# Kernel tuning notes

Hardware: AMD Instinct MI355X
Metric: run time of the kernel (lower is better)

Reference implementation:

```python
"""Four-layer hybrid bidirectional encoder trunk with interleaved token mixers.

Layer i uses mixer (i mod 3): A = windowed GQA (+-128) with per-head sink logit and ALiBi,
B = dense GQA with 2-D axial rotary positions over the token grid, C = LongNet-style
dilated sliding-window GQA (three (window, dilation) head groups merged by their softmax
denominators, with ALiBi). Every mixer is a Mamba-style widened branch: one combined input
projection yields q | k | v | gate columns, the attention output is multiplied by SiLU(gate)
and sent through one output projection. Pre-RMSNorm before each sub-layer, per-head QK RMSNorm
inside every attention. No separate channel mixer.

Inputs: x (BATCH, SEQ, D_MODEL) float32 plus per-layer parameters.
Output: (BATCH, SEQ, D_MODEL).
"""
import jax, jax.numpy as jnp
from jax import lax
import numpy as np

D_MODEL = 1024
BATCH = 1
SEQ = 16384
DEPTH = 4

HEAD_DIM = 64
N_MIXERS = 3
NORM_EPS = 1e-6
GRID_W = 64
A_HEADS = 16
A_KV = 4
A_G = A_HEADS // A_KV
A_WINDOW = 128
A_BLOCK = 128
B_HEADS = 16
B_KV = 4
B_G = B_HEADS // B_KV
B_BLOCK = 128
ROPE_THETA = 10000.0
C_GROUPS = ((128, 1), (512, 4), (2048, 16))
C_NGROUPS = len(C_GROUPS)
C_HEADS_PER_GROUP = 8
C_KV = 2
C_G = C_HEADS_PER_GROUP // C_KV
C_HEADS = C_NGROUPS * C_HEADS_PER_GROUP
C_BLOCK = max(w // d // 2 for w, d in C_GROUPS)

A_QW = A_HEADS * HEAD_DIM
A_KVW = A_KV * HEAD_DIM
A_OUT = A_QW
B_QW = B_HEADS * HEAD_DIM
B_KVW = B_KV * HEAD_DIM
B_OUT = B_QW
C_QW = C_HEADS * HEAD_DIM
C_KVW = C_NGROUPS * C_KV * HEAD_DIM
C_OUT = C_HEADS_PER_GROUP * HEAD_DIM
IN_WIDTH = (A_QW + 2 * A_KVW + A_OUT, B_QW + 2 * B_KVW + B_OUT, C_QW + 2 * C_KVW + C_OUT)
OUT_WIDTH = (A_OUT, B_OUT, C_OUT)


def rms_norm(x, gain):
    xf = x.astype(jnp.float32)
    y = xf * lax.rsqrt(jnp.mean(xf * xf, axis=-1, keepdims=True) + NORM_EPS)
    return (y * gain.astype(jnp.float32)).astype(x.dtype)


def alibi_slopes(n):
    return jnp.asarray(2.0 ** (-8.0 * np.arange(1, n + 1) / n), dtype=jnp.float32)


def banded_attention(q, k, v, half, block, slopes, dist_scale, sink, length):
    """Bidirectional local attention |u - u'| <= half, in banded blocks.
    q: (N, L, KV, G, Dh); k, v: (N, L, KV, Dh); L multiple of block, block >= half.
    slopes: (KV, G); ALiBi bias -slope * dist_scale * |u - u'|; sink: (KV, G) or None.
    Keys at positions >= length are masked. Returns out (N, L, KV, G, Dh) and
    log softmax denominator (N, L, KV, G) in float32."""
    n, L, kvh, g, dh = q.shape
    nb = L // block
    qb = q.reshape(n, nb, block, kvh, g, dh).astype(jnp.float32)

    def windows(t):
        tp = jnp.pad(t, ((0, 0), (block, block), (0, 0), (0, 0))).reshape(n, nb + 2, block, kvh, dh)
        return jnp.concatenate([tp[:, :-2], tp[:, 1:-1], tp[:, 2:]], axis=2).astype(jnp.float32)

    kw, vw = windows(k), windows(v)
    s = jnp.einsum("nbqkgd,nbckd->nbkgqc", qb, kw) * (dh ** -0.5)
    a = jnp.arange(block)[:, None]
    c = jnp.arange(3 * block)[None, :]
    rel = c - block - a
    kpos = jnp.arange(nb)[:, None, None] * block - block + c
    valid = (jnp.abs(rel) <= half) & (((kpos >= 0) & (kpos < length)) | (rel == 0))
    bias = -(slopes * dist_scale)[:, :, None, None] * jnp.abs(rel).astype(jnp.float32)
    s = jnp.where(valid[None, :, None, None], s + bias, -jnp.inf)
    m = jnp.max(s, axis=-1, keepdims=True)
    if sink is not None:
        sk = sink.astype(jnp.float32)[:, :, None, None]
        m = jnp.maximum(m, sk)
    p = jnp.exp(s - m)
    den = jnp.sum(p, axis=-1, keepdims=True)
    if sink is not None:
        den = den + jnp.exp(sk - m)
    o = jnp.einsum("nbkgqc,nbckd->nbqkgd", p / den, vw).reshape(n, L, kvh, g, dh)
    lse = jnp.moveaxis((m + jnp.log(den))[..., 0], 4, 2).reshape(n, L, kvh, g)
    return o.astype(q.dtype), lse


def mixer_a(h, w_in, q_gain, k_gain, sink, w_out):
    """Windowed (+-A_WINDOW) GQA with per-head sink logit, QK-norm, ALiBi, SiLU gate."""
    B, S, _ = h.shape
    q, k, v, gate = jnp.split(h @ w_in, [A_QW, A_QW + A_KVW, A_QW + 2 * A_KVW], axis=-1)
    q = rms_norm(q.reshape(B, S, A_KV, A_G, HEAD_DIM), q_gain)
    k = rms_norm(k.reshape(B, S, A_KV, HEAD_DIM), k_gain)
    v = v.reshape(B, S, A_KV, HEAD_DIM)
    slopes = alibi_slopes(A_HEADS).reshape(A_KV, A_G)
    o, _ = banded_attention(q, k, v, A_WINDOW, A_BLOCK, slopes, 1.0, sink.reshape(A_KV, A_G), S)
    return (o.reshape(B, S, A_OUT) * jax.nn.silu(gate)) @ w_out


def axial_rope_tables(S):
    rows = S // GRID_W
    row = jnp.repeat(jnp.arange(rows), GRID_W).astype(jnp.float32)
    col = jnp.tile(jnp.arange(GRID_W), rows).astype(jnp.float32)
    axis_dim = HEAD_DIM // 2
    freqs = 1.0 / (ROPE_THETA ** (jnp.arange(0, axis_dim, 2, dtype=jnp.float32) / axis_dim))
    ang = jnp.concatenate([row[:, None] * freqs, col[:, None] * freqs], axis=-1)
    return jnp.cos(ang), jnp.sin(ang)


def apply_rope(x, cos, sin):
    xf = x.astype(jnp.float32).reshape(*x.shape[:-1], HEAD_DIM // 2, 2)
    x1, x2 = xf[..., 0], xf[..., 1]
    out = jnp.stack([x1 * cos - x2 * sin, x1 * sin + x2 * cos], axis=-1)
    return out.reshape(x.shape).astype(x.dtype)


def dense_block_attention(q, k, v):
    """Bidirectional full GQA, swept in B_BLOCK-query blocks. q: (B,S,KV,G,Dh); k,v: (B,S,KV,Dh)."""
    B, S, kvh, g, dh = q.shape
    nb = S // B_BLOCK
    qb = jnp.moveaxis(q.reshape(B, nb, B_BLOCK, kvh, g, dh), 1, 0)
    kf, vf = k.astype(jnp.float32), v.astype(jnp.float32)

    def one_block(qblk):
        s = jnp.einsum("bqkgd,bskd->bkgqs", qblk.astype(jnp.float32), kf) * (dh ** -0.5)
        return jnp.einsum("bkgqs,bskd->bqkgd", jax.nn.softmax(s, axis=-1), vf)

    o = lax.map(one_block, qb)
    return jnp.moveaxis(o, 0, 1).reshape(B, S, kvh, g, dh).astype(q.dtype)


def mixer_b(h, w_in, q_gain, k_gain, w_out):
    """Dense GQA with QK RMSNorm and 2-D axial rotary positions, SiLU gate."""
    B, S, _ = h.shape
    q, k, v, gate = jnp.split(h @ w_in, [B_QW, B_QW + B_KVW, B_QW + 2 * B_KVW], axis=-1)
    q = rms_norm(q.reshape(B, S, B_KV, B_G, HEAD_DIM), q_gain)
    k = rms_norm(k.reshape(B, S, B_KV, HEAD_DIM), k_gain)
    v = v.reshape(B, S, B_KV, HEAD_DIM)
    cos, sin = axial_rope_tables(S)
    q = apply_rope(q, cos[None, :, None, None, :], sin[None, :, None, None, :])
    k = apply_rope(k, cos[None, :, None, :], sin[None, :, None, :])
    o = dense_block_attention(q, k, v)
    return (o.reshape(B, S, B_OUT) * jax.nn.silu(gate)) @ w_out


def to_strided(t, dil, L, Lp):
    B = t.shape[0]
    rest = t.shape[2:]
    t = jnp.moveaxis(t.reshape(B, L, dil, *rest), 2, 1).reshape(B * dil, L, *rest)
    return jnp.pad(t, ((0, 0), (0, Lp - L)) + ((0, 0),) * len(rest))


def from_strided(t, B, dil, L):
    rest = t.shape[2:]
    t = t[:, :L].reshape(B, dil, L, *rest)
    return jnp.moveaxis(t, 1, 2).reshape(B, L * dil, *rest)


def mixer_c(h, w_in, q_gain, k_gain, w_out):
    """LongNet-style dilated sliding-window GQA, groups merged by softmax denominators, SiLU gate."""
    B, S, _ = h.shape
    q, k, v, gate = jnp.split(h @ w_in, [C_QW, C_QW + C_KVW, C_QW + 2 * C_KVW], axis=-1)
    q = rms_norm(q.reshape(B, S, C_NGROUPS, C_KV, C_G, HEAD_DIM), q_gain)
    k = rms_norm(k.reshape(B, S, C_NGROUPS, C_KV, HEAD_DIM), k_gain)
    v = v.reshape(B, S, C_NGROUPS, C_KV, HEAD_DIM)
    slopes = alibi_slopes(C_HEADS).reshape(C_NGROUPS, C_KV, C_G)
    outs, lses = [], []
    for gi, (window, dil) in enumerate(C_GROUPS):
        half = window // dil // 2
        L = S // dil
        Lp = -(-L // C_BLOCK) * C_BLOCK
        qg = to_strided(q[:, :, gi], dil, L, Lp)
        kg = to_strided(k[:, :, gi], dil, L, Lp)
        vg = to_strided(v[:, :, gi], dil, L, Lp)
        o, lse = banded_attention(qg, kg, vg, half, C_BLOCK, slopes[gi], float(dil), None, L)
        outs.append(from_strided(o, B, dil, L))
        lses.append(from_strided(lse, B, dil, L))
    w = jax.nn.softmax(jnp.stack(lses, axis=0), axis=0)
    o = jnp.sum(w[..., None] * jnp.stack(outs, axis=0).astype(jnp.float32), axis=0).astype(h.dtype)
    return (o.reshape(B, S, C_OUT) * jax.nn.silu(gate)) @ w_out


def setup_inputs(seed: int = 0) -> dict:
    key = jax.random.key(seed)
    keys = jax.random.split(key, 1 + 6 * DEPTH)
    out = {"x": jax.random.normal(keys[0], (BATCH, SEQ, D_MODEL), jnp.float32)}
    for i in range(DEPTH):
        kind = i % N_MIXERS
        k = keys[1 + 6 * i: 7 + 6 * i]
        in_w, out_w = IN_WIDTH[kind], OUT_WIDTH[kind]
        out[f"l{i}_norm"] = 1.0 + 0.02 * jax.random.normal(k[0], (D_MODEL,), jnp.float32)
        out[f"l{i}_w_in"] = jax.random.normal(k[1], (D_MODEL, in_w), jnp.float32) * D_MODEL ** -0.5
        out[f"l{i}_q_gain"] = 1.0 + 0.02 * jax.random.normal(k[2], (HEAD_DIM,), jnp.float32)
        out[f"l{i}_k_gain"] = 1.0 + 0.02 * jax.random.normal(k[3], (HEAD_DIM,), jnp.float32)
        if kind == 0:
            out[f"l{i}_sink"] = 0.5 * jax.random.normal(k[4], (A_HEADS,), jnp.float32)
        out[f"l{i}_w_out"] = jax.random.normal(k[5], (out_w, D_MODEL), jnp.float32) * out_w ** -0.5
    return out


def reference(x, l0_norm, l0_w_in, l0_q_gain, l0_k_gain, l0_sink, l0_w_out,
              l1_norm, l1_w_in, l1_q_gain, l1_k_gain, l1_w_out,
              l2_norm, l2_w_in, l2_q_gain, l2_k_gain, l2_w_out,
              l3_norm, l3_w_in, l3_q_gain, l3_k_gain, l3_sink, l3_w_out):
    mixers = (mixer_a, mixer_b, mixer_c)
    layers = (
        (l0_norm, (l0_w_in, l0_q_gain, l0_k_gain, l0_sink, l0_w_out)),
        (l1_norm, (l1_w_in, l1_q_gain, l1_k_gain, l1_w_out)),
        (l2_norm, (l2_w_in, l2_q_gain, l2_k_gain, l2_w_out)),
        (l3_norm, (l3_w_in, l3_q_gain, l3_k_gain, l3_sink, l3_w_out)),
    )
    for i in range(DEPTH):
        norm, params = layers[i]
        x = x + mixers[i % N_MIXERS](rms_norm(x, norm), *params)
    return x
```

## Files before the change

kernel.hip:

```cpp
#include <hip/hip_runtime.h>
#include <hip/hip_cooperative_groups.h>
#include <cstdio>
#ifndef PROBE_P3
#define PROBE_P3 0
#endif
#ifndef PROBE_P1
#define PROBE_P1 0
#endif
#ifndef PROBE_B
#define PROBE_B 0
#endif
#ifndef PROBE_AC
#define PROBE_AC 0
#endif
namespace cg = cooperative_groups;

typedef unsigned short bf16_t;
typedef short bf16x8 __attribute__((ext_vector_type(8)));
typedef float f32x16 __attribute__((ext_vector_type(16)));
typedef float f32x4 __attribute__((ext_vector_type(4)));
typedef float f32x2 __attribute__((ext_vector_type(2)));
typedef unsigned u32x4 __attribute__((ext_vector_type(4)));
typedef unsigned u32x2 __attribute__((ext_vector_type(2)));
typedef __bf16 bf2_t __attribute__((ext_vector_type(2)));
// ... 70 lines not shown
      u32x2 w8;
      w8.x = (unsigned)cvt4_fp8(32.f * tile[(kc + 0) * 65 + nn], 32.f * tile[(kc + 1) * 65 + nn], 32.f * tile[(kc + 2) * 65 + nn], 32.f * tile[(kc + 3) * 65 + nn]);
      w8.y = (unsigned)cvt4_fp8(32.f * tile[(kc + 4) * 65 + nn], 32.f * tile[(kc + 5) * 65 + nn], 32.f * tile[(kc + 6) * 65 + nn], 32.f * tile[(kc + 7) * 65 + nn]);
      *(u32x2*)(j.dst8 + (size_t)(j.n0 + nn) * 1024 + j.k0 + kc) = w8;
    } else {
      *(u32x4*)(j.dst + (size_t)(j.n0 + nn) * j.K + j.k0 + kc) = w;
    }
  }
  __syncthreads();
}

DI void phase0(const Params& p, char* lds) {
  int tid_ = threadIdx.x; asm volatile("" : "+v"(tid_));
  const int tid = tid_, G = gridDim.x, lane = tid & 63, wid = tid >> 6;
  float* tile = (float*)lds;
  int cum[9]; cum[0] = 0;
#pragma unroll
  for (int l = 0; l < 4; ++l) { const int kind = l % 3; cum[2 * l + 1] = cum[2 * l] + 16 * (nin_of(kind) / 64); cum[2 * l + 2] = cum[2 * l + 1] + (outw_of(kind) / 64) * 16; }
  const int total = cum[8];
  if ((int)blockIdx.x < total) {
    float va[16], vb[16];
    TJob ja = tj_decode(p, blockIdx.x, cum), jb{};
    tj_load(ja, va, tid);
    for (int job = blockIdx.x; job < total; job += 2 * G) {
      const bool hb = job + G < total, hc = job + 2 * G < total;
      if (hb) { jb = tj_decode(p, job + G, cum); tj_load(jb, vb, tid); }
      tj_store(ja, va, tile, tid);
      if (hc) { ja = tj_decode(p, job + 2 * G, cum); tj_load(ja, va, tid); }
      if (hb) tj_store(jb, vb, tile, tid);
    }
  }
  for (int r0 = blockIdx.x * 4 + wid; r0 < S; r0 += G * 16) {
    f32x4 v[4][4];
#pragma unroll
    for (int q = 0; q < 4; ++q) {
      const int r = r0 + q * G * 4;
      if (r < S) {
#pragma unroll
        for (int i = 0; i < 4; ++i) v[q][i] = *(const f32x4*)(p.x + (size_t)r * DM + i * 256 + lane * 4);
      }
    }
#pragma unroll
    for (int q = 0; q < 4; ++q) {
      const int r = r0 + q * G * 4;
      if (r < S) {
        float ss = 0.f;
#pragma unroll
        for (int i = 0; i < 4; ++i) {
          const f32x4 x4 = v[q][i];
          ss += x4.x * x4.x + x4.y * x4.y + x4.z * x4.z + x4.w * x4.w;
          u32x2 w; w.x = pk_bf16(x4.x, x4.y); w.y = pk_bf16(x4.z, x4.w);
          *(u32x2*)(p.xb + (size_t)r * DM + i * 256 + lane * 4) = w;
        }
#pragma unroll
        for (int o = 32; o >= 1; o >>= 1) ss += __shfl_xor(ss, o);
        if (lane == 0) p.rs[r] = ss;
        else if (lane < 4) p.rs[lane * S + r] = 0.f;
      }
    }
  }
  for (int gt = blockIdx.x * 256 + tid; gt < 320 * 16; gt += G * 256) {
    const int n = gt >> 4, m = gt & 15, nn = n < 256 ? n : n - 256;
    const double b = sqrt(sqrt(10.0));
    double pw = 1.0;
    for (int i = 0; i < m; ++i) pw *= b;
    const float freq = 1.0f / (float)pw;
    const float ang = (float)nn * freq;
    const double a = (double)ang;
    const double kq = rint(a * 0.15915494309189535);
    double r = fma(-kq, 6.283185307179586, a);
    r = fma(-kq, 2.4492935982947064e-16, r);
    const double r2 = r * r;
    double c = 1.0, s = r, tc = 1.0, ts = r;
    for (int q = 1; q <= 14; ++q) {
      tc *= -r2 / (double)((2 * q - 1) * (2 * q)); c += tc;
      ts *= -r2 / (double)((2 * q) * (2 * q + 1)); s += ts;
    }
    f32x2 o; o.x = (float)c; o.y = (float)s;
    p.rope[gt] = o;
  }
}

typedef int v8i __attribute__((ext_vector_type(8)));
#define MFMA8(a, b, c, bfmt) __builtin_amdgcn_mfma_scale_f32_32x32x64_f8f6f4((a), (b), (c), 0, (bfmt), 0, 0, 0, 0)
#define MFMA4(a, b, c) __builtin_amdgcn_mfma_scale_f32_32x32x64_f8f6f4((a), (b), (c), 4, 4, 0, 123, 0, 127)
DI v8i widen4(u32x4 a) { typedef int i4 __attribute__((ext_vector_type(4))); const i4 b = __builtin_bit_cast(i4, a); return __builtin_shufflevector(b, b, 0, 1, 2, 3, -1, -1, -1, -1); }
DI int off8(int row, int c) { return row * 64 + ((c ^ ((row >> 2) & 3)) << 4); }
DI v8i ld32(const char* p0, const char* p1) {
  const u32x4 a = *(const u32x4*)p0, b = *(const u32x4*)p1;
  v8i r; r[0] = a.x; r[1] = a.y; r[2] = a.z; r[3] = a.w; r[4] = b.x; r[5] = b.y; r[6] = b.z; r[7] = b.w; return r;
}

template <bool F8>
DI void gemm_tile(const bf16_t* __restrict__ A, const bf16_t* __restrict__ B, int K, int f0, int t0, char* lds, f32x16 (&acc)[2][2]) {
  int tid_ = threadIdx.x; asm volatile("" : "+v"(tid_));
  const int tid = tid_, lane = tid & 63, wid = tid >> 6, wm = wid >> 1, wn = wid & 1, l32 = lane & 31, h = lane >> 5;
  const int r0 = tid >> 3, c = tid & 7;
#pragma unroll
  for (int i = 0; i < 2; ++i)
#pragma unroll
    for (int j = 0; j < 2; ++j)
#pragma unroll
      for (int r = 0; r < 16; ++r) acc[i][j][r] = 0.f;
  const bf16_t* ag = A + (size_t)(f0 + r0) * K + c * 8;
  const bf16_t* bg = B + (size_t)(t0 + r0) * K + c * 8;
  const int nk = K >> 6;
  u32x4 R0[8], R1[8];
  auto gload = [&](u32x4 (&R)[8], int kt) {
#pragma unroll
    for (int i = 0; i < 4; ++i) { R[i] = *(const u32x4*)(ag + (size_t)(32 * i) * K + kt * 64); R[4 + i] = *(const u32x4*)(bg + (size_t)(32 * i) * K + kt * 64); }
  };
  auto lstore = [&](const u32x4 (&R)[8], int buf) {
    char* d = lds + buf * 32768;
#pragma unroll
    for (int i = 0; i < 4; ++i) { const int off = lds_off(r0 + 32 * i, c); *(u32x4*)(d + off) = R[i]; *(u32x4*)(d + 16384 + off) = R[4 + i]; }
  };
  auto step = [&](int kt, u32x4 (&Ra)[8], const u32x4 (&Rb)[8]) {
    if (kt + 2 < nk) gload(Ra, kt + 2);
    __builtin_amdgcn_sched_barrier(0);
    const char* a = lds + (kt & 1) * 32768;
    const char* b = a + 16384;
    if constexpr (F8) {
#pragma unroll
      for (int ks = 0; ks < 2; ++ks) {
        v8i a8[2], b8[2];
#pragma unroll
        for (int i = 0; i < 2; ++i) {
          a8[i] = ld32(a + lds_off(wm * 64 + i * 32 + l32, 4 * ks + 2 * h), a + lds_off(wm * 64 + i * 32 + l32, 4 * ks + 2 * h + 1));
          b8[i] = ld32(b + lds_off(wn * 64 + i * 32 + l32, 4 * ks + 2 * h), b + lds_off(wn * 64 + i * 32 + l32, 4 * ks + 2 * h + 1));
        }
        __builtin_amdgcn_sched_barrier(0);
#pragma unroll
        for (int i = 0; i < 2; ++i)
#pragma unroll
          for (int j = 0; j < 2; ++j) acc[i][j] = MFMA8(a8[i], b8[j], acc[i][j], 0);
        __builtin_amdgcn_sched_barrier(0);
      }
      if (kt + 1 < nk) lstore(Rb, (kt + 1) & 1);
      __syncthreads();
      return;
    }
    bf16x8 af[2][2], bf[2][2];
#pragma unroll
    for (int i = 0; i < 2; ++i) { af[0][i] = *(const bf16x8*)(a + lds_off(wm * 64 + i * 32 + l32, h)); bf[0][i] = *(const bf16x8*)(b + lds_off(wn * 64 + i * 32 + l32, h)); }
#pragma unroll
    for (int kk = 0; kk < 4; ++kk) {
      if (kk < 3) {
#pragma unroll
        for (int i = 0; i < 2; ++i) { af[(kk + 1) & 1][i] = *(const bf16x8*)(a + lds_off(wm * 64 + i * 32 + l32, 2 * (kk + 1) + h)); bf[(kk + 1) & 1][i] = *(const bf16x8*)(b + lds_off(wn * 64 + i * 32 + l32, 2 * (kk + 1) + h)); }
      }
      __builtin_amdgcn_sched_barrier(0);
#pragma unroll
      for (int i = 0; i < 2; ++i)
#pragma unroll
        for (int j = 0; j < 2; ++j) acc[i][j] = MFMA32(af[kk & 1][i], bf[kk & 1][j], acc[i][j]);
      __builtin_amdgcn_sched_barrier(0);
    }
    if (kt + 1 < nk) lstore(Rb, (kt + 1) & 1);
    __syncthreads();
  };
  gload(R0, 0);
  gload(R1, 1);
  __syncthreads();
  lstore(R0, 0);
  __syncthreads();
#pragma unroll 1
  for (int kt = 0; kt < nk; kt += 2) { step(kt, R0, R1); step(kt + 1, R1, R0); }
}

DI void phase_inproj(const Params& p, int l, char* lds) {
  const int kind = l % 3, NIN = nin_of(kind), NF = NIN / 128, QW = qw_of(kind), KVW = kvw_of(kind), OW = outw_of(kind);
  const int nqh = QW / 64, nkh = KVW / 64;
  int tid_ = threadIdx.x; asm volatile("" : "+v"(tid_));
  const int tid = tid_, lane = tid & 63, wid = tid >> 6, wm = wid >> 1, wn = wid & 1, l32 = lane & 31, h = lane >> 5;
  const float* rs = p.rs + l * S;
  const int ntiles = NF * (S / 128);
  for (int idx = blockIdx.x; idx < ntiles; idx += gridDim.x) {
    const int ti = idx / NF, fi = idx - ti * NF; int f0 = fi * 128, t0 = ti * 128;
    f32x16 acc[2][2];
    if (l == 1) gemm_tile<true>((const bf16_t*)p.wt8, (const bf16_t*)p.xb8, 512, f0, t0, lds, acc);
    else gemm_tile<false>(p.wt_in[l], p.xb, 1024, f0, t0, lds, acc);
    asm volatile("" : "+s"(t0), "+s"(f0));
    const int hb = (f0 >> 6) + wm;
    char* wl = lds + wid * 9216;
#pragma unroll
    for (int j = 0; j < 2; ++j) {
      const int t = t0 + wn * 64 + j * 32 + l32;
      const float rsc = __builtin_amdgcn_rsqf(rs[t] * (1.0f / 1024.0f) + EPS) * (l == 1 ? 0.03125f : 1.0f);
      float v[2][16];
#pragma unroll
      for (int i = 0; i < 2; ++i)
#pragma unroll
        for (int r = 0; r < 16; ++r) v[i][r] = acc[i][j][r] * rsc;
      if (hb < nqh + nkh) {
        const bool isq = hb < nqh;
        const float* gain = isq ? p.qg[l] : p.kg[l];
        float ss = 0.f;
#pragma unroll
        for (int i = 0; i < 2; ++i)
#pragma unroll
          for (int r = 0; r < 16; ++r) ss += v[i][r] * v[i][r];
        ss += __shfl_xor(ss, 32);
        const float nrm = __builtin_amdgcn_rsqf(ss * (1.0f / 64.0f) + EPS) * (isq ? 0.125f * LOG2E : 1.0f);
#pragma unroll
        for (int i = 0; i < 2; ++i)
#pragma unroll
          for (int g = 0; g < 4; ++g) {
            const f32x4 gv = *(const f32x4*)(gain + 32 * i + 8 * g + 4 * h);
            v[i][4 * g + 0] *= nrm * gv.x; v[i][4 * g + 1] *= nrm * gv.y; v[i][4 * g + 2] *= nrm * gv.z; v[i][4 * g + 3] *= nrm * gv.w;
          }
        if (kind == 1) {
#pragma unroll
          for (int i = 0; i < 2; ++i) {
            const f32x2* tab = p.rope + (i == 0 ? (t >> 6) : (256 + (t & 63))) * 16;
#pragma unroll
            for (int g = 0; g < 4; ++g)
#pragma unroll
              for (int e = 0; e < 2; ++e) {
                const f32x2 cs = tab[4 * g + 2 * h + e];
                const float x1 = v[i][4 * g + 2 * e], x2 = v[i][4 * g + 2 * e + 1];
                v[i][4 * g + 2 * e] = x1 * cs.x - x2 * cs.y;
                v[i][4 * g + 2 * e + 1] = x1 * cs.y + x2 * cs.x;
              }
          }
        }
        if (kind == 1) {
          const float mul = isq ? 8.f : 2.f;
          u32x4 w4;
#pragma unroll
          for (int i = 0; i < 2; ++i)
#pragma unroll
            for (int gp = 0; gp < 2; ++gp) {
              unsigned w = 0;
#pragma unroll
              for (int q = 0; q < 8; ++q) {
                const float x = v[i][8 * gp + q] * mul, ax = __builtin_fabsf(x);
                unsigned code = (ax > 0.25f) + (ax > 0.75f) + (ax > 1.25f) + (ax > 1.75f) + (ax > 2.5f) + (ax > 3.5f) + (ax > 5.0f);
                code |= x < 0.f ? 8u : 0u;
                w |= code << (4 * q);
              }
              w4[2 * i + gp] = w;
            }
          unsigned char* qk4 = isq ? (unsigned char*)p.Q + ((size_t)hb * S + t) * 32 : (unsigned char*)p.K + ((size_t)(hb - nqh) * S + t) * 32;
          *(u32x4*)(qk4 + h * 16) = w4;
        } else {
#pragma unroll
          for (int i = 0; i < 2; ++i)
#pragma unroll
            for (int g = 0; g < 4; ++g) {
              u32x2 w; w.x = pk_bf16(v[i][4 * g], v[i][4 * g + 1]); w.y = pk_bf16(v[i][4 * g + 2], v[i][4 * g + 3]);
              *(u32x2*)(wl + (j * 32 + l32) * 144 + (32 * i + 8 * g + 4 * h) * 2) = w;
            }
        }
      } else if (hb < nqh + 2 * nkh) {
        if (kind == 1) {
#pragma unroll
          for (int i = 0; i < 2; ++i)
#pragma unroll
            for (int r = 0; r < 16; ++r) {
              const int d = 32 * i + 8 * (r >> 2) + 4 * h + (r & 3);
              *(unsigned char*)(wl + d * 68 + j * 32 + l32) = (unsigned char)(__builtin_amdgcn_cvt_pk_fp8_f32(v[i][r], v[i][r], 0, false) & 0xff);
            }
        } else
#pragma unroll
        for (int i = 0; i < 2; ++i)
#pragma unroll
          for (int r = 0; r < 16; r += 2) {
            const unsigned w = pk_bf16(v[i][r], v[i][r + 1]);
            const int d = 32 * i + 8 * (r >> 2) + 4 * h + (r & 3);
            *(bf16_t*)(wl + d * 132 + (j * 32 + l32) * 2) = (bf16_t)(w & 0xffff);
            *(bf16_t*)(wl + (d + 1) * 132 + (j * 32 + l32) * 2) = (bf16_t)(w >> 16);
          }
      } else {
#pragma unroll
        for (int i = 0; i < 2; ++i)
#pragma unroll
          for (int g = 0; g < 4; ++g) {
            float s4[4];
#pragma unroll
            for (int e = 0; e < 4; ++e) { const float u = v[i][4 * g + e]; s4[e] = u * __builtin_amdgcn_rcpf(1.0f + __builtin_amdgcn_exp2f(-u * LOG2E)); }
            u32x2 w; w.x = pk_bf16(s4[0], s4[1]); w.y = pk_bf16(s4[2], s4[3]);
            *(u32x2*)(wl + (j * 32 + l32) * 144 + (32 * i + 8 * g + 4 * h) * 2) = w;
          }
      }
    }
    const int tb = t0 + wn * 64;
    if (kind == 1 && hb < nqh + 2 * nkh) {
      if (hb < nqh + nkh) {
      } else {
        unsigned char* vbase = (unsigned char*)p.Vt + ((size_t)(hb - nqh - nkh) * 256 + (tb >> 6)) * 4096;
#pragma unroll
        for (int ps = 0; ps < 4; ++ps) {
          const int id = ps * 64 + lane, d = id >> 2, cq = id & 3, hh = cq >> 1, mq = cq & 1;
          const char* src = wl + d * 68 + 32 * mq + 4 * hh;
          u32x4 val; val.x = *(const unsigned*)(src); val.y = *(const unsigned*)(src + 8); val.z = *(const unsigned*)(src + 16); val.w = *(const unsigned*)(src + 24);
          *(u32x4*)(vbase + d * 64 + 16 * cq) = val;
        }
      }
    } else if (hb >= nqh + nkh && hb < nqh + 2 * nkh) {
      const int slot = hb - nqh - nkh;
      const int dsh = kind == 2 ? 2 * (slot >> 1) : 0, dil = 1 << dsh;
      bf16_t* vbase = p.Vt + (size_t)slot * 64 * S;
#pragma unroll 4
      for (int ps = 0; ps < 16; ++ps) {
        const int u = ps * 64 + lane, d = u >> 4, m = u & 15, c = m & (dil - 1), kq = m >> dsh;
        const char* src = wl + d * 132 + (c + dil * 4 * kq) * 2;
        const unsigned a0 = *(const bf16_t*)(src), a1 = *(const bf16_t*)(src + dil * 2), a2 = *(const bf16_t*)(src + dil * 4), a3 = *(const bf16_t*)(src + dil * 6);
        u32x2 w; w.x = a0 | (a1 << 16); w.y = a2 | (a3 << 16);
        const int pi = (c << (14 - dsh)) + (tb >> dsh) + 4 * kq;
        const int lo = pi & 15, pos = (pi & ~15) | (lo & 3) | (((lo >> 2) & 1) << 3) | (((lo >> 3) & 1) << 2);
        *(u32x2*)(vbase + (size_t)(pos >> 6) * 4096 + d * 64 + (pos & 63)) = w;
      }
    } else {
      bf16_t* dbase; size_t pitch;
      if (hb < nqh) { dbase = p.Q + (size_t)tb * QW + hb * 64; pitch = QW; }
      else if (hb < nqh + nkh) { dbase = p.K + ((size_t)(hb - nqh) * S + tb) * 64; pitch = 64; }
      else { dbase = p.SG + (size_t)tb * OW + (hb - nqh - 2 * nkh) * 64; pitch = OW; }
#pragma unroll
      for (int ps = 0; ps < 8; ++ps) {
        const int row = ps * 8 + (lane >> 3), ch = lane & 7;
        const u32x4 val = *(const u32x4*)(wl + row * 144 + ch * 16);
        *(u32x4*)(dbase + (size_t)row * pitch + ch * 8) = val;
      }
    }
  }
}

DI void phase_outproj(const Params& p, int l, char* lds, bool dry = false) {
  const int kind = l % 3, OW = outw_of(kind);
  int tid_ = threadIdx.x; asm volatile("" : "+v"(tid_));
  const int tid = tid_, lane = tid & 63, wid = tid >> 6, wm = wid >> 1, wn = wid & 1, l32 = lane & 31, h = lane >> 5;
  const float* xres = l == 0 ? p.x : p.out;
  float* rsn = p.rs + (l + 1) * S;
  const int ntiles = 8 * (S / 128);
  for (int idx = blockIdx.x; idx < ntiles; idx += gridDim.x) {
    const int ti = idx >> 3, fi = idx & 7; int f0 = fi * 128, t0 = ti * 128;
    f32x16 acc[2][2];
    gemm_tile<false>(p.wt_out[l], p.OG, OW, f0, t0, lds, acc);
    asm volatile("" : "+s"(t0), "+s"(f0));
    char* wl = lds + wid * 8704;
#pragma unroll
    for (int j = 0; j < 2; ++j) {
#pragma unroll
      for (int i = 0; i < 2; ++i)
#pragma unroll
        for (int g = 0; g < 4; ++g) {
          f32x4 a; a.x = acc[i][j][4 * g]; a.y = acc[i][j][4 * g + 1]; a.z = acc[i][j][4 * g + 2]; a.w = acc[i][j][4 * g + 3];
          *(f32x4*)(wl + l32 * 272 + (32 * i + 8 * g + 4 * h) * 4) = a;
        }
#pragma unroll
      for (int ps = 0; ps < 8; ++ps) {
        const int row = ps * 4 + (lane >> 4), ch = lane & 15;
        const f32x4 a = *(const f32x4*)(wl + row * 272 + ch * 16);
        const int t = t0 + wn * 64 + j * 32 + row;
        const size_t o = (size_t)t * DM + f0 + wm * 64 + ch * 4;
        f32x4 xv = *(const f32x4*)(xres + o);
        xv.x += a.x; xv.y += a.y; xv.z += a.z; xv.w += a.w;
        *(f32x4*)(p.out + o) = xv;
        if (l < 3) {
          if (l == 0) { *(int*)(p.xb8 + o) = cvt4_fp8(xv.x, xv.y, xv.z, xv.w); }
          else { u32x2 w; w.x = pk_bf16(xv.x, xv.y); w.y = pk_bf16(xv.z, xv.w); *(u32x2*)(p.xb + o) = w; }
          float ss = xv.x * xv.x + xv.y * xv.y + xv.z * xv.z + xv.w * xv.w;
          ss += __shfl_xor(ss, 1); ss += __shfl_xor(ss, 2); ss += __shfl_xor(ss, 4); ss += __shfl_xor(ss, 8);
          if (ch == 0 && !dry) atomicAdd(rsn + t, ss);
        }
      }
    }
  }
}

template <bool MASKED>
DI void attn_group(const bf16_t* __restrict__ Qp, int qld, const bf16_t* __restrict__ Kp, int kld, const bf16_t* __restrict__ Vtp,
                   int T0, int qs, int dsh, int W, float slope_c, float sc, float Mc, f32x16 (&oacc)[2], float& lsum, char* lds) {
  int tid_ = threadIdx.x; asm volatile("" : "+v"(tid_));
  const int tid = tid_, lane = tid & 63, wid = tid >> 6, l32 = lane & 31, h = lane >> 5;
  const int dil = 1 << dsh, L = S >> dsh, c_d = T0 & (dil - 1), U0 = T0 >> dsh;
  const int tq = T0 + qs * (wid * 32 + l32);
  const int tq_lo = T0 + qs * (wid * 32), tq_hi = tq_lo + qs * 31;
  bf16x8 qf[4];
// ... 154 lines not shown
    pw1.x = pk_bf16(pv[8], pv[9]); pw1.y = pk_bf16(pv[10], pv[11]); pw1.z = pk_bf16(pv[12], pv[13]); pw1.w = pk_bf16(pv[14], pv[15]);
    ls0 += pv[2]; ls1 += pv[3];                                                                                        FENCE();
    oacc[1] = MFMA32(vf[1][1], pf[1], oacc[1]); vf[1][1] = *(const bf16x8*)(vcur + vo11);
    ls0 += pv[4]; ls1 += pv[5]; ls0 += pv[6]; ls1 += pv[7]; ls0 += pv[8]; ls1 += pv[9]; ls0 += pv[10]; ls1 += pv[11]; ls0 += pv[12]; ls1 += pv[13]; ls0 += pv[14]; ls1 += pv[15];
    asm volatile("" : "+v"(ls0), "+v"(ls1));
    FENCE();
    pf[0] = __builtin_bit_cast(bf16x8, pw0); pf[1] = __builtin_bit_cast(bf16x8, pw1);
  };
  gload(R0, 0);
  gload(R1, 1);
  lstore(R0, 0);
  lstore(R1, 1);
  gload(R0, 2);
  __syncthreads();
  {
    f32x16 z;
#pragma unroll
    for (int r = 0; r < 16; ++r) z[r] = 0.f;
    SA = z;
#pragma unroll
    for (int kk = 0; kk < 4; ++kk) SA = MFMA32(*(const bf16x8*)(lds + koff[kk]), qf[kk], SA);
#pragma unroll
    for (int kk = 0; kk < 4; ++kk) kf[kk] = *(const bf16x8*)(lds + 4096 + koff[kk]);
    const u32x4 zz = {0u, 0u, 0u, 0u};
    pf[0] = __builtin_bit_cast(bf16x8, zz); pf[1] = pf[0];
#pragma unroll
    for (int s = 0; s < 2; ++s)
#pragma unroll
      for (int i = 0; i < 2; ++i) vf[s][i] = *(const bf16x8*)(lds + 8192 + lds_off(32 * i + l32, 2 * s + h));
  }
  int bcur = 0;
  auto tile = [&](int t, u32x4 (&Rload)[4], const u32x4 (&Rstore)[4]) {
    if (t + 3 < n) gload(Rload, t + 3);
    FENCE();
    const int bnext = bcur == 2 ? 0 : bcur + 1, bwr = bnext == 2 ? 0 : bnext + 1;
    const char* cur = lds + bcur * 16384;
    const char* nxt = lds + bnext * 16384;
    half(SA, SB, nxt, cur + 8192, 0);
    half(SB, SA, nxt + 4096, cur + 8192, 1);
    if (t + 2 < n) lstore(Rstore, bwr);
    bcur = bnext;
    __syncthreads();
  };
#pragma unroll 1
  for (int t = 0; t < n; t += 2) { tile(t, R1, R0); tile(t + 1, R0, R1); }
#pragma unroll
  for (int s = 0; s < 2; ++s)
#pragma unroll
    for (int i = 0; i < 2; ++i) oacc[i] = MFMA32(vf[s][i], pf[s], oacc[i]);
  lsum += ls0 + ls1;
}


template <bool SHIFTED>
DI void attn_dense_fp8(const unsigned char* __restrict__ Qp, const unsigned char* __restrict__ Kp, const unsigned char* __restrict__ Vp, int T0, float shift,
                       f32x16 (&oacc)[2], float& lsum, char* lds) {
  int tid_ = threadIdx.x; asm volatile("" : "+v"(tid_));
  const int tid = tid_, lane = tid & 63, wid = tid >> 6, l32 = lane & 31, h = lane >> 5;
  const int tq = T0 + wid * 32 + l32;
  const v8i qf = widen4(*(const u32x4*)(Qp + (size_t)tq * 32 + h * 16));
  const int lr = tid >> 2, lc = (tid & 3) ^ ((lr >> 2) & 3);
  const unsigned goff = (unsigned)(lr * 64 + lc * 16);
#define kg (Kp + goff)
#define vg (Vp + goff)
  constexpr int n = S / 64;
  const int kP = (wid & 1) * 64 + lane, krow = kP >> 1, kc = (kP & 1) ^ ((krow >> 3) & 1);
  const unsigned koff4 = (unsigned)(krow * 32 + kc * 16);
  int fo4[2];
#pragma unroll
  for (int x = 0; x < 2; ++x) fo4[x] = (32 * x + l32) * 32 + ((h ^ ((l32 >> 3) & 1)) << 4);
  int fo[2][2];
#pragma unroll
  for (int x = 0; x < 2; ++x) { fo[x][0] = off8(32 * x + l32, 2 * h); fo[x][1] = off8(32 * x + l32, 2 * h + 1); }
  f32x16 zs;
#pragma unroll
  for (int r = 0; r < 16; ++r) zs[r] = 0.f;
  f32x16 SA[2], SB[2];
  v8i kf[2], vf[2], pf;
  float ls0 = 0.f, ls1 = 0.f;
#define FENCE() __builtin_amdgcn_sched_barrier(0)
#define EXA(i) pa[i] = __builtin_amdgcn_exp2f(SHIFTED ? Sc[0][i] - shift : Sc[0][i])
#define EXB(i) pb[i] = __builtin_amdgcn_exp2f(SHIFTED ? Sc[1][i] - shift : Sc[1][i])
  auto tile = [&](const f32x16 (&Sc)[2], f32x16 (&Sn)[2], const char* k2, const char* v0) {
    float pa[16], pb[16];
    FENCE();
    Sn[0] = MFMA4(kf[0], qf, zs);
    EXA(0); EXA(1); EXA(2); EXA(3); EXA(4); EXA(5); EXA(6); EXA(7); EXA(8); EXA(9); EXA(10);                     FENCE();
    oacc[0] = MFMA8(vf[0], pf, oacc[0], 1);     kf[0] = widen4(*(const u32x4*)(k2 + fo4[0]));
    EXA(11); EXA(12); EXA(13); EXA(14); EXA(15); EXB(0); EXB(1); EXB(2); EXB(3); EXB(4); EXB(5);
    v8i pn;
#pragma unroll
    for (int w = 0; w < 4; ++w) pn[w] = cvt4_bf8(pa[4 * w], pa[4 * w + 1], pa[4 * w + 2], pa[4 * w + 3]);
#pragma unroll
    for (int r = 0; r < 16; r += 2) { ls0 += pa[r]; ls1 += pa[r + 1]; }
    asm volatile("" : "+v"(ls0), "+v"(ls1));                                                                    FENCE();
    Sn[1] = MFMA4(kf[1], qf, zs);               vf[0] = ld32(v0 + fo[0][0], v0 + fo[0][1]);
    EXB(6); EXB(7); EXB(8); EXB(9); EXB(10); EXB(11); EXB(12); EXB(13); EXB(14); EXB(15);                         FENCE();
    oacc[1] = MFMA8(vf[1], pf, oacc[1], 1);     kf[1] = widen4(*(const u32x4*)(k2 + fo4[1]));
    FENCE();
    vf[1] = ld32(v0 + fo[1][0], v0 + fo[1][1]);
#pragma unroll
    for (int w = 0; w < 4; ++w) pn[4 + w] = cvt4_bf8(pb[4 * w], pb[4 * w + 1], pb[4 * w + 2], pb[4 * w + 3]);
#pragma unroll
    for (int r = 0; r < 16; r += 2) { ls0 += pb[r]; ls1 += pb[r + 1]; }
    asm volatile("" : "+v"(ls0), "+v"(ls1));
    FENCE();
    pf = pn;
  };
  auto tbase = [&](int k) { return ((k >> 1) & 3) * 16384 + (k & 1) * 8192; };
  const int wsel = __builtin_amdgcn_readfirstlane(wid >> 1);
  auto dmav = [&](int k) { glds16(Vp + (size_t)k * 4096 + goff, lds + tbase(k) + 4096 + tid * 16); };
  auto dmak = [&](int kpair) { const int k = kpair + wsel; glds16(Kp + (size_t)k * 2048 + koff4, lds + tbase(k) + kP * 16); };
  dmav(0); dmav(1); dmav(2); dmav(3); dmav(4); dmav(5);
  dmak(0); dmak(2); dmak(4);
  asm volatile("s_waitcnt vmcnt(0)" ::: "memory");
  __builtin_amdgcn_s_barrier();
  {
    kf[0] = widen4(*(const u32x4*)(lds + fo4[0])); kf[1] = widen4(*(const u32x4*)(lds + fo4[1]));
    SA[0] = MFMA4(kf[0], qf, zs); SA[1] = MFMA4(kf[1], qf, zs);
    kf[0] = widen4(*(const u32x4*)(lds + 8192 + fo4[0])); kf[1] = widen4(*(const u32x4*)(lds + 8192 + fo4[1]));
    vf[0] = ld32(lds + 4096 + fo[0][0], lds + 4096 + fo[0][1]); vf[1] = ld32(lds + 4096 + fo[1][0], lds + 4096 + fo[1][1]);
#pragma unroll
    for (int w = 0; w < 8; ++w) pf[w] = 0;
  }
#pragma unroll 1
  for (int t8 = 0; t8 < n; t8 += 8) {
#pragma unroll
    for (int u = 0; u < 4; ++u) {
      const int t = t8 + 2 * u;
      const bool more = t + 6 < n;
      if (more) {
        char* d = lds + ((u + 3) & 3) * 16384;
        glds16(Vp + (size_t)(t + 6) * 4096 + goff, d + 4096 + tid * 16);
        glds16(Vp + (size_t)(t + 7) * 4096 + goff, d + 8192 + 4096 + tid * 16);
        glds16(Kp + (size_t)(t + 6 + wsel) * 2048 + koff4, d + wsel * 8192 + kP * 16);
      }
      tile(SA, SB, lds + ((u + 1) & 3) * 16384, lds + u * 16384 + 4096);
      tile(SB, SA, lds + ((u + 1) & 3) * 16384 + 8192, lds + u * 16384 + 8192 + 4096);
      if (more) asm volatile("s_waitcnt vmcnt(3) lgkmcnt(0)" ::: "memory");
      else asm volatile("s_waitcnt vmcnt(0) lgkmcnt(0)" ::: "memory");
      __builtin_amdgcn_s_barrier();
    }
  }
  oacc[0] = MFMA8(vf[0], pf, oacc[0], 1);
  oacc[1] = MFMA8(vf[1], pf, oacc[1], 1);
  lsum += ls0 + ls1;
#undef EXA
#undef EXB
#undef kg
#undef vg
}

DI float gain_bound(const float* qg, const float* kg) {
  float a = 0.f, b = 0.f;
  for (int i = 0; i < 64; ++i) { a = fmaxf(a, fabsf(qg[i])); b = fmaxf(b, fabsf(kg[i])); }
  return 8.0f * a * b;
}

DI void attn_store(const Params& p, const f32x16 (&oacc)[2], float ltot, int t, int OW, int ocol) {
  const int h = (threadIdx.x & 63) >> 5;
  const float inv = 1.0f / ltot;
#pragma unroll
  for (int i = 0; i < 2; ++i)
#pragma unroll
    for (int g = 0; g < 4; ++g) {
      const size_t o = (size_t)t * OW + ocol + 32 * i + 8 * g + 4 * h;
      const u32x2 sg = *(const u32x2*)(p.SG + o);
      u32x2 w;
      w.x = pk_bf16(oacc[i][4 * g] * inv * bf_lo(sg.x), oacc[i][4 * g + 1] * inv * bf_hi(sg.x));
      w.y = pk_bf16(oacc[i][4 * g + 2] * inv * bf_lo(sg.y), oacc[i][4 * g + 3] * inv * bf_hi(sg.y));
      *(u32x2*)(p.OG + o) = w;
    }
}

DI void phase_attn(const Params& p, int l, char* lds) {
  const int kind = l % 3;
  const int tid = threadIdx.x, lane = tid & 63, wid = tid >> 6, l32 = lane & 31;
  const float bound = gain_bound(p.qg[l], p.kg[l]);
  const float sc = 0.125f * LOG2E;
  if (kind == 0) {
    for (int idx = blockIdx.x; idx < 16 * 128; idx += gridDim.x) {
      const int head = idx & 15, qt = idx >> 4, T0 = qt * 128;
      const float sk = p.sink[l][head], M = fmaxf(bound, sk);
      const float slope = exp2f(-0.5f * (float)(head + 1));
      f32x16 oacc[2]; float lsum = 0.f;
#pragma unroll
      for (int i = 0; i < 2; ++i)
#pragma unroll
        for (int r = 0; r < 16; ++r) oacc[i][r] = 0.f;
      attn_group<true>(p.Q + head * 64, 1024, p.K + (size_t)(head >> 2) * S * 64, 64, p.Vt + (size_t)(head >> 2) * 64 * S, T0, 1, 0, 128, slope * LOG2E, sc, M * LOG2E, oacc, lsum, lds);
      float ltot = lsum + __shfl_xor(lsum, 32);
      ltot += __builtin_amdgcn_exp2f((sk - M) * LOG2E);
      attn_store(p, oacc, ltot, T0 + wid * 32 + l32, 1024, head * 64);
    }
  } else if (kind == 1) {
    for (int idx = blockIdx.x; idx < 16 * 128; idx += gridDim.x) {
      const int kvh = (idx & 7) >> 1, rest = ((idx >> 3) << 1) | (idx & 1), head = kvh * 4 + (rest & 3), qt = rest >> 2, T0 = qt * 128;
      f32x16 oacc[2]; float lsum = 0.f;
#pragma unroll
      for (int i = 0; i < 2; ++i)
#pragma unroll
        for (int r = 0; r < 16; ++r) oacc[i][r] = 0.f;
      const float Mc = bound * LOG2E;
      if (Mc > 14.f) attn_dense_fp8<true>((const unsigned char*)p.Q + (size_t)head * S * 32, (const unsigned char*)p.K + (size_t)kvh * S * 32, (const unsigned char*)p.Vt + (size_t)kvh * 64 * S, T0, Mc - 14.f, oacc, lsum, lds);
      else attn_dense_fp8<false>((const unsigned char*)p.Q + (size_t)head * S * 32, (const unsigned char*)p.K + (size_t)kvh * S * 32, (const unsigned char*)p.Vt + (size_t)kvh * 64 * S, T0, 0.f, oacc, lsum, lds);
      const float ltot = lsum + __shfl_xor(lsum, 32);
      attn_store(p, oacc, ltot, T0 + wid * 32 + l32, 1024, head * 64);
    }
  } else {
    for (int idx = blockIdx.x; idx < 8 * 128; idx += gridDim.x) {
      const int slot = idx & 7, set = idx >> 3, T0 = (set >> 4) * 2048 + (set & 15);
      f32x16 oacc[2]; float lsum = 0.f;
#pragma unroll
      for (int i = 0; i < 2; ++i)
#pragma unroll
        for (int r = 0; r < 16; ++r) oacc[i][r] = 0.f;
      for (int gi = 0; gi < 3; ++gi) {
        const int head = gi * 8 + slot, kvs = gi * 2 + (slot >> 2), dsh = 2 * gi, W = 64 << dsh;
        const float slope = exp2f(-8.0f * (float)(head + 1) / 24.0f);
        attn_group<true>(p.Q + head * 64, 1536, p.K + (size_t)kvs * S * 64, 64, p.Vt + (size_t)kvs * 64 * S, T0, 16, dsh, W, slope * LOG2E, sc, bound * LOG2E, oacc, lsum, lds);
      }
      const float ltot = lsum + __shfl_xor(lsum, 32);
      attn_store(p, oacc, ltot, T0 + 16 * (wid * 32 + l32), 512, slot * 64);
    }
  }
}


// ... 138 lines not shown
```

Baseline: 1.820 ms.

## Switch mixer-B V and P operands to FP6 MFMA with hardware FP4/FP6 conversions

Mixer B's V tensor is now stored as FP6 (e2m3), and the softmax probabilities P are packed as BF6 (e3m2). The PV product uses the scaled MFMA in f6 format in place of fp8/bf8, and V fragment loads shrink to 24 bytes. The software threshold FP4 quantizer for Q/K is replaced by the hardware cvt_scalef32_pk_fp4 instruction with ldexp scaling. The V staging layout in LDS changes to swizzled fp32 with a larger per-wave region. All warps now issue both K loads, and the inner u-loop is no longer unrolled. The goal is to cut V bandwidth and LDS footprint and to reduce conversion ALU work, at the cost of lower precision and more LDS use during the in-projection.

```diff
diff --git a/kernel.hip b/kernel.hip
--- a/kernel.hip
+++ b/kernel.hip
@@ -176,6 +176,16 @@
 }
 
 typedef int v8i __attribute__((ext_vector_type(8)));
+typedef int v6i __attribute__((ext_vector_type(6)));
+#ifndef PSCALE
+#define PSCALE 1.0f
+#endif
+#define MFMA6(a, b, c) __builtin_amdgcn_mfma_scale_f32_32x32x64_f8f6f4((a), (b), (c), 2, 3, 0, 127, 0, 127)
+DI v8i widen6(v6i a) { return __builtin_shufflevector(a, a, 0, 1, 2, 3, 4, 5, -1, -1); }
+DI v8i ld24(const char* p0, const char* p1) {
+  const u32x4 a = *(const u32x4*)p0; const u32x2 b = *(const u32x2*)p1;
+  v6i r; r[0] = a.x; r[1] = a.y; r[2] = a.z; r[3] = a.w; r[4] = b.x; r[5] = b.y; return widen6(r);
+}
 #define MFMA8(a, b, c, bfmt) __builtin_amdgcn_mfma_scale_f32_32x32x64_f8f6f4((a), (b), (c), 0, (bfmt), 0, 0, 0, 0)
 #define MFMA4(a, b, c) __builtin_amdgcn_mfma_scale_f32_32x32x64_f8f6f4((a), (b), (c), 4, 4, 0, 123, 0, 127)
 DI v8i widen4(u32x4 a) { typedef int i4 __attribute__((ext_vector_type(4))); const i4 b = __builtin_bit_cast(i4, a); return __builtin_shufflevector(b, b, 0, 1, 2, 3, -1, -1, -1, -1); }
@@ -276,7 +286,7 @@
     else gemm_tile<false>(p.wt_in[l], p.xb, 1024, f0, t0, lds, acc);
     asm volatile("" : "+s"(t0), "+s"(f0));
     const int hb = (f0 >> 6) + wm;
-    char* wl = lds + wid * 9216;
+    char* wl = lds + wid * (kind == 1 ? 16384 : 9216);
 #pragma unroll
     for (int j = 0; j < 2; ++j) {
       const int t = t0 + wn * 64 + j * 32 + l32;
@@ -319,20 +329,18 @@
           }
         }
         if (kind == 1) {
-          const float mul = isq ? 8.f : 2.f;
+          const int mexp = isq ? 3 : 1;
           u32x4 w4;
 #pragma unroll
           for (int i = 0; i < 2; ++i)
 #pragma unroll
             for (int gp = 0; gp < 2; ++gp) {
               unsigned w = 0;
-#pragma unroll
-              for (int q = 0; q < 8; ++q) {
-                const float x = v[i][8 * gp + q] * mul, ax = __builtin_fabsf(x);
-                unsigned code = (ax > 0.25f) + (ax > 0.75f) + (ax > 1.25f) + (ax > 1.75f) + (ax > 2.5f) + (ax > 3.5f) + (ax > 5.0f);
-                code |= x < 0.f ? 8u : 0u;
-                w |= code << (4 * q);
-              }
+              const int r8 = 8 * gp;
+              w = __builtin_amdgcn_cvt_scalef32_pk_fp4_f32(w, __builtin_ldexpf(v[i][r8 + 0], mexp), __builtin_ldexpf(v[i][r8 + 1], mexp), 1.0f, 0);
+              w = __builtin_amdgcn_cvt_scalef32_pk_fp4_f32(w, __builtin_ldexpf(v[i][r8 + 2], mexp), __builtin_ldexpf(v[i][r8 + 3], mexp), 1.0f, 1);
+              w = __builtin_amdgcn_cvt_scalef32_pk_fp4_f32(w, __builtin_ldexpf(v[i][r8 + 4], mexp), __builtin_ldexpf(v[i][r8 + 5], mexp), 1.0f, 2);
+              w = __builtin_amdgcn_cvt_scalef32_pk_fp4_f32(w, __builtin_ldexpf(v[i][r8 + 6], mexp), __builtin_ldexpf(v[i][r8 + 7], mexp), 1.0f, 3);
               w4[2 * i + gp] = w;
             }
           unsigned char* qk4 = isq ? (unsigned char*)p.Q + ((size_t)hb * S + t) * 32 : (unsigned char*)p.K + ((size_t)(hb - nqh) * S + t) * 32;
@@ -352,8 +360,8 @@
           for (int i = 0; i < 2; ++i)
 #pragma unroll
             for (int r = 0; r < 16; ++r) {
-              const int d = 32 * i + 8 * (r >> 2) + 4 * h + (r & 3);
-              *(unsigned char*)(wl + d * 68 + j * 32 + l32) = (unsigned char)(__builtin_amdgcn_cvt_pk_fp8_f32(v[i][r], v[i][r], 0, false) & 0xff);
+              const int d = 32 * i + 8 * (r >> 2) + 4 * h + (r & 3), tl = j * 32 + l32;
+              *(float*)(wl + d * 256 + (((tl >> 2) ^ (d & 15)) << 4) + (tl & 3) * 4) = v[i][r];
             }
         } else
 #pragma unroll
@@ -383,12 +391,22 @@
       if (hb < nqh + nkh) {
       } else {
         unsigned char* vbase = (unsigned char*)p.Vt + ((size_t)(hb - nqh - nkh) * 256 + (tb >> 6)) * 4096;
-#pragma unroll
-        for (int ps = 0; ps < 4; ++ps) {
-          const int id = ps * 64 + lane, d = id >> 2, cq = id & 3, hh = cq >> 1, mq = cq & 1;
-          const char* src = wl + d * 68 + 32 * mq + 4 * hh;
-          u32x4 val; val.x = *(const unsigned*)(src); val.y = *(const unsigned*)(src + 8); val.z = *(const unsigned*)(src + 16); val.w = *(const unsigned*)(src + 24);
-          *(u32x4*)(vbase + d * 64 + 16 * cq) = val;
+#pragma unroll 1
+        for (int hh = 0; hh < 2; ++hh) {
+          const int d = lane;
+          f32x16 va, vb2;
+#pragma unroll
+          for (int g = 0; g < 4; ++g) {
+            const f32x4 x0 = *(const f32x4*)(wl + d * 256 + (((2 * g + hh) ^ (d & 15)) << 4));
+            const f32x4 x1 = *(const f32x4*)(wl + d * 256 + (((8 + 2 * g + hh) ^ (d & 15)) << 4));
+            va[4 * g] = x0.x; va[4 * g + 1] = x0.y; va[4 * g + 2] = x0.z; va[4 * g + 3] = x0.w;
+            vb2[4 * g] = x1.x; vb2[4 * g + 1] = x1.y; vb2[4 * g + 2] = x1.z; vb2[4 * g + 3] = x1.w;
+          }
+          const v6i w6 = __builtin_amdgcn_cvt_scalef32_2xpk16_fp6_f32(va, vb2, 1.0f);
+          unsigned char* dst = vbase + d * 64 + hh * 32;
+          u32x4 lo4; lo4.x = w6[0]; lo4.y = w6[1]; lo4.z = w6[2]; lo4.w = w6[3];
+          u32x2 hi2; hi2.x = w6[4]; hi2.y = w6[5];
+          *(u32x4*)dst = lo4; *(u32x2*)(dst + 16) = hi2;
         }
       }
     } else if (hb >= nqh + nkh && hb < nqh + 2 * nkh) {
@@ -709,50 +727,47 @@
 #define EXA(i) pa[i] = __builtin_amdgcn_exp2f(SHIFTED ? Sc[0][i] - shift : Sc[0][i])
 #define EXB(i) pb[i] = __builtin_amdgcn_exp2f(SHIFTED ? Sc[1][i] - shift : Sc[1][i])
   auto tile = [&](const f32x16 (&Sc)[2], f32x16 (&Sn)[2], const char* k2, const char* v0) {
-    float pa[16], pb[16];
+    f32x16 pa, pb;
     FENCE();
     Sn[0] = MFMA4(kf[0], qf, zs);
     EXA(0); EXA(1); EXA(2); EXA(3); EXA(4); EXA(5); EXA(6); EXA(7); EXA(8); EXA(9); EXA(10);                     FENCE();
-    oacc[0] = MFMA8(vf[0], pf, oacc[0], 1);     kf[0] = widen4(*(const u32x4*)(k2 + fo4[0]));
+    oacc[0] = MFMA6(vf[0], pf, oacc[0]);        kf[0] = widen4(*(const u32x4*)(k2 + fo4[0]));
     EXA(11); EXA(12); EXA(13); EXA(14); EXA(15); EXB(0); EXB(1); EXB(2); EXB(3); EXB(4); EXB(5);
-    v8i pn;
-#pragma unroll
-    for (int w = 0; w < 4; ++w) pn[w] = cvt4_bf8(pa[4 * w], pa[4 * w + 1], pa[4 * w + 2], pa[4 * w + 3]);
 #pragma unroll
     for (int r = 0; r < 16; r += 2) { ls0 += pa[r]; ls1 += pa[r + 1]; }
     asm volatile("" : "+v"(ls0), "+v"(ls1));                                                                    FENCE();
-    Sn[1] = MFMA4(kf[1], qf, zs);               vf[0] = ld32(v0 + fo[0][0], v0 + fo[0][1]);
+    Sn[1] = MFMA4(kf[1], qf, zs);               vf[0] = ld24(v0 + fo[0][0], v0 + (fo[0][0] ^ 16));
     EXB(6); EXB(7); EXB(8); EXB(9); EXB(10); EXB(11); EXB(12); EXB(13); EXB(14); EXB(15);                         FENCE();
-    oacc[1] = MFMA8(vf[1], pf, oacc[1], 1);     kf[1] = widen4(*(const u32x4*)(k2 + fo4[1]));
+    oacc[1] = MFMA6(vf[1], pf, oacc[1]);        kf[1] = widen4(*(const u32x4*)(k2 + fo4[1]));
     FENCE();
-    vf[1] = ld32(v0 + fo[1][0], v0 + fo[1][1]);
-#pragma unroll
-    for (int w = 0; w < 4; ++w) pn[4 + w] = cvt4_bf8(pb[4 * w], pb[4 * w + 1], pb[4 * w + 2], pb[4 * w + 3]);
+    vf[1] = ld24(v0 + fo[1][0], v0 + (fo[1][0] ^ 16));
+    const v6i pn6 = __builtin_amdgcn_cvt_scalef32_2xpk16_bf6_f32(pa, pb, PSCALE);
 #pragma unroll
     for (int r = 0; r < 16; r += 2) { ls0 += pb[r]; ls1 += pb[r + 1]; }
     asm volatile("" : "+v"(ls0), "+v"(ls1));
     FENCE();
-    pf = pn;
+    pf = widen6(pn6);
   };
   auto tbase = [&](int k) { return ((k >> 1) & 3) * 16384 + (k & 1) * 8192; };
-  const int wsel = __builtin_amdgcn_readfirstlane(wid >> 1);
-  auto dmav = [&](int k) { glds16(Vp + (size_t)k * 4096 + goff, lds + tbase(k) + 4096 + tid * 16); };
-  auto dmak = [&](int kpair) { const int k = kpair + wsel; glds16(Kp + (size_t)k * 2048 + koff4, lds + tbase(k) + kP * 16); };
-  dmav(0); dmav(1); dmav(2); dmav(3); dmav(4); dmav(5);
-  dmak(0); dmak(2); dmak(4);
+  auto dmat = [&](int k) {
+    char* d = lds + tbase(k);
+    glds16(Vp + (size_t)k * 4096 + goff, d + 4096 + tid * 16);
+    glds16(Kp + (size_t)k * 2048 + koff4, d + kP * 16);
+  };
+  dmat(0); dmat(1); dmat(2); dmat(3); dmat(4); dmat(5);
   asm volatile("s_waitcnt vmcnt(0)" ::: "memory");
   __builtin_amdgcn_s_barrier();
   {
     kf[0] = widen4(*(const u32x4*)(lds + fo4[0])); kf[1] = widen4(*(const u32x4*)(lds + fo4[1]));
     SA[0] = MFMA4(kf[0], qf, zs); SA[1] = MFMA4(kf[1], qf, zs);
     kf[0] = widen4(*(const u32x4*)(lds + 8192 + fo4[0])); kf[1] = widen4(*(const u32x4*)(lds + 8192 + fo4[1]));
-    vf[0] = ld32(lds + 4096 + fo[0][0], lds + 4096 + fo[0][1]); vf[1] = ld32(lds + 4096 + fo[1][0], lds + 4096 + fo[1][1]);
+    vf[0] = ld24(lds + 4096 + fo[0][0], lds + 4096 + (fo[0][0] ^ 16)); vf[1] = ld24(lds + 4096 + fo[1][0], lds + 4096 + (fo[1][0] ^ 16));
 #pragma unroll
     for (int w = 0; w < 8; ++w) pf[w] = 0;
   }
 #pragma unroll 1
   for (int t8 = 0; t8 < n; t8 += 8) {
-#pragma unroll
+#pragma unroll 1
     for (int u = 0; u < 4; ++u) {
       const int t = t8 + 2 * u;
       const bool more = t + 6 < n;
@@ -760,17 +775,17 @@
         char* d = lds + ((u + 3) & 3) * 16384;
         glds16(Vp + (size_t)(t + 6) * 4096 + goff, d + 4096 + tid * 16);
         glds16(Vp + (size_t)(t + 7) * 4096 + goff, d + 8192 + 4096 + tid * 16);
-        glds16(Kp + (size_t)(t + 6 + wsel) * 2048 + koff4, d + wsel * 8192 + kP * 16);
+        glds16(Kp + (size_t)(t + 6) * 2048 + koff4, d + kP * 16); glds16(Kp + (size_t)(t + 7) * 2048 + koff4, d + 8192 + kP * 16);
       }
       tile(SA, SB, lds + ((u + 1) & 3) * 16384, lds + u * 16384 + 4096);
       tile(SB, SA, lds + ((u + 1) & 3) * 16384 + 8192, lds + u * 16384 + 8192 + 4096);
-      if (more) asm volatile("s_waitcnt vmcnt(3) lgkmcnt(0)" ::: "memory");
+      if (more) asm volatile("s_waitcnt vmcnt(4) lgkmcnt(0)" ::: "memory");
       else asm volatile("s_waitcnt vmcnt(0) lgkmcnt(0)" ::: "memory");
       __builtin_amdgcn_s_barrier();
     }
   }
-  oacc[0] = MFMA8(vf[0], pf, oacc[0], 1);
-  oacc[1] = MFMA8(vf[1], pf, oacc[1], 1);
+  oacc[0] = MFMA6(vf[0], pf, oacc[0]);
+  oacc[1] = MFMA6(vf[1], pf, oacc[1]);
   lsum += ls0 + ls1;
 #undef EXA
 #undef EXB
```

After: 1.800 ms. Within noise of the previous version (-1.1%).
